# Optimization experiments

Measured on AMD Instinct MI355X. Metric: run time of the kernel, lower is better.

The kernel has to match this reference:

```python
import math
import jax, jax.numpy as jnp
from jax import lax
import numpy as np

D_MODEL = 2048
BATCH = 1
SEQ = 8192
DEPTH = 4

BRANCH_WIDTH = D_MODEL // 2
N_BRANCHES = 3
MLSTM_HEADS = 4
MLSTM_HEAD_DIM = BRANCH_WIDTH // MLSTM_HEADS
MLSTM_CHUNK = 128
N_MLSTM_GATES = 2 * 2 * MLSTM_HEADS
HYENA_WIDTH = BRANCH_WIDTH
HYENA_BANDS = 16
HYENA_EMB = 2 * HYENA_BANDS + 1
HYENA_FILTER_HIDDEN = 64
S5_WIDTH = BRANCH_WIDTH
S5_GROUP = 16
S5_GROUPS = S5_WIDTH // S5_GROUP
S5_STATE = 64
PEER_HEADS = 8
PEER_KEYS = 128
PEER_TOPK = 16
PEER_QDIM = 256
PEER_HALF = PEER_QDIM // 2
N_EXPERTS = PEER_KEYS * PEER_KEYS
PEER_BLOCK = 128
IN_COLS = 4 * BRANCH_WIDTH + N_MLSTM_GATES + 3 * HYENA_WIDTH + S5_WIDTH + N_BRANCHES * D_MODEL
ALPHA = (2 * DEPTH) ** 0.25
BETA = (8 * DEPTH) ** -0.25
LN_EPS = 1e-5
F32 = jnp.float32


def _layer_norm(x, g, b):
    xf = x.astype(F32)
    mu = xf.mean(-1, keepdims=True)
    var = jnp.square(xf - mu).mean(-1, keepdims=True)
    y = (xf - mu) * lax.rsqrt(var + LN_EPS)
    return (y * g.astype(F32) + b.astype(F32)).astype(x.dtype)


def _split_in(proj):
    sizes = (BRANCH_WIDTH,) * 4 + (N_MLSTM_GATES, 3 * HYENA_WIDTH, S5_WIDTH, N_BRANCHES * D_MODEL)
    idx = np.cumsum(sizes)[:-1].tolist()
    return jnp.split(proj, idx, axis=-1)


def _mlstm_chunk_step(carry, inp):
    c_state, n_state, m_state = carry
    q, k, v, log_i, log_f = inp
    L = q.shape[2]
    b = jnp.cumsum(log_f, axis=-1)
    tri = jnp.tril(jnp.ones((L, L), dtype=bool))
    log_d = jnp.where(tri, b[..., :, None] - b[..., None, :] + log_i[..., None, :], -jnp.inf)
    m_inter = b + m_state[..., None]
    m_t = jnp.maximum(m_inter, log_d.max(-1))
    inter = jnp.exp(m_inter - m_t)
    s = jnp.einsum('bhtd,bhsd->bhts', q, k) * jnp.exp(log_d - m_t[..., None])
    num = jnp.einsum('bhts,bhse->bhte', s, v) + inter[..., None] * jnp.einsum('bhtd,bhde->bhte', q, c_state)
    den = s.sum(-1) + inter * jnp.einsum('bhtd,bhd->bht', q, n_state)
    h = num / jnp.maximum(jnp.abs(den), jnp.exp(-m_t))[..., None]
    b_last = b[..., -1]
    log_w = b_last[..., None] - b + log_i
    m_new = jnp.maximum(b_last + m_state, log_w.max(-1))
    w = jnp.exp(log_w - m_new[..., None])
    decay = jnp.exp(b_last + m_state - m_new)
    c_new = decay[..., None, None] * c_state + jnp.einsum('bhs,bhsd,bhse->bhde', w, k, v)
    n_new = decay[..., None] * n_state + jnp.einsum('bhs,bhsd->bhd', w, k)
    return (c_new, n_new, m_new), h


def _mlstm_scan(q, k, v, log_i, log_f):
    bsz, nh, s, d = q.shape
    nc = s // MLSTM_CHUNK

    def chunks(t):
        t = t.reshape(bsz, nh, nc, MLSTM_CHUNK, *t.shape[3:])
        return jnp.moveaxis(t, 2, 0)

    init = (jnp.zeros((bsz, nh, d, d), F32), jnp.zeros((bsz, nh, d), F32), jnp.zeros((bsz, nh), F32))
    _, h = lax.scan(_mlstm_chunk_step, init, (chunks(q), chunks(k), chunks(v), chunks(log_i), chunks(log_f)))
    return jnp.moveaxis(h, 0, 2).reshape(bsz, nh, s, d)


def _mlstm_branch(q, k, v, o, gates, gate_bias, norm_gain):
    bsz, s, _ = q.shape

    def heads(t):
        return t.astype(F32).reshape(bsz, s, MLSTM_HEADS, MLSTM_HEAD_DIM).transpose(0, 2, 1, 3)

    qh, kh, vh = heads(q), heads(k) * (MLSTM_HEAD_DIM ** -0.5), heads(v)
    g = gates.astype(F32).reshape(bsz, s, 2, 2, MLSTM_HEADS) + gate_bias.astype(F32)
    g = jnp.moveaxis(g, 1, -1)
    log_i = g[:, :, 0]
    log_f = jax.nn.log_sigmoid(g[:, :, 1])
    h_fwd = _mlstm_scan(qh, kh, vh, log_i[:, 0], log_f[:, 0])

    def flip(t):
        return jnp.flip(t, axis=2)

    h_bwd = flip(_mlstm_scan(flip(qh), flip(kh), flip(vh), flip(log_i[:, 1]), flip(log_f[:, 1])))
    h = (h_fwd + h_bwd).transpose(0, 2, 1, 3)
    h = jax.nn.sigmoid(o.astype(F32)).reshape(bsz, s, MLSTM_HEADS, MLSTM_HEAD_DIM) * h
    mu = h.mean(-1, keepdims=True)
    var = jnp.square(h - mu).mean(-1, keepdims=True)
    h = ((h - mu) * lax.rsqrt(var + LN_EPS)).reshape(bsz, s, BRANCH_WIDTH) * norm_gain.astype(F32)
    return h.astype(q.dtype)


def _centred_short_conv(x, w, b):
    s = x.shape[1]
    xp = jnp.pad(x, ((0, 0), (1, 1), (0, 0)))
    return xp[:, :s] * w[0] + xp[:, 1:s + 1] * w[1] + xp[:, 2:] * w[2] + b


def _hyena_filters(seq_len, w1, b1, w2, b2, freq, w3, decay):
    pos = jnp.arange(seq_len, dtype=F32)
    t = pos / (seq_len - 1)
    bands = jnp.linspace(1e-4, HYENA_BANDS - 1, HYENA_BANDS, dtype=F32)
    ang = 2.0 * math.pi * pos[:, None] * bands[None, :] / seq_len
    feat = jnp.concatenate([t[:, None], jnp.cos(ang), -jnp.sin(ang)], axis=-1)
    freq = freq.astype(F32)
    h = jnp.sin(freq[0] * (feat @ w1.astype(F32) + b1.astype(F32)))
    h = jnp.sin(freq[1] * (h @ w2.astype(F32) + b2.astype(F32)))
    filt = (h @ w3.astype(F32)).reshape(seq_len, 2, HYENA_WIDTH)
    filt = filt * jnp.exp(-t[:, None, None] * jnp.abs(decay.astype(F32))[None])
    return filt / (jnp.sum(jnp.abs(filt), axis=0, keepdims=True) + 1e-6)


def _hyena_branch(p, conv_w, conv_b, w1, b1, w2, b2, freq, w3, decay, skip):
    seq_len = p.shape[1]
    u = _centred_short_conv(p, conv_w, conv_b)
    x0, x1, v = jnp.split(u, 3, axis=-1)
    z = (x1 * v).astype(F32)
    filt = _hyena_filters(seq_len, w1, b1, w2, b2, freq, w3, decay)
    two_sided = jnp.concatenate([filt[:, 0], jnp.zeros_like(filt[:1, 0]), jnp.flip(filt[1:, 1], axis=0)], axis=0)
    z_f = jnp.fft.rfft(z, n=2 * seq_len, axis=1)
    h_f = jnp.fft.rfft(two_sided, axis=0)
    y = jnp.fft.irfft(z_f * h_f[None], n=2 * seq_len, axis=1)[:, :seq_len]
    y = y + skip.astype(F32) * z
    return x0 * y.astype(x0.dtype)


def _ssm_combine(e1, e2):
    a1, b1 = e1
    a2, b2 = e2
    return a2 * a1, a2 * b1 + b2


def _s5_branch(u, lam_re, lam_im, log_step, b_re, b_im, c_re, c_im, skip):
    bsz, s, _ = u.shape
    ug = u.astype(F32).reshape(bsz, s, S5_GROUPS, S5_GROUP)
    lam = lax.complex(lam_re.astype(F32), lam_im.astype(F32))
    step = jnp.exp(log_step.astype(F32))[..., None]
    a_bar = jnp.exp(lam * step)
    b_mat = lax.complex(b_re.astype(F32), b_im.astype(F32))
    b_bar = ((a_bar - 1.0) / lam)[..., None] * b_mat
    c_mat = lax.complex(c_re.astype(F32), c_im.astype(F32))

    def run(d, reverse):
        bu = jnp.einsum('gpn,bsgn->bsgp', b_bar[d], ug)
        a = jnp.broadcast_to(a_bar[d], bu.shape)
        _, states = lax.associative_scan(_ssm_combine, (a, bu), reverse=reverse, axis=1)
        return jnp.einsum('gnp,bsgp->bsgn', c_mat[d], states).real

    y = run(0, False) + run(1, True) + skip.astype(F32).reshape(S5_GROUPS, S5_GROUP) * ug
    return y.reshape(bsz, s, S5_WIDTH).astype(u.dtype)


def _mixer(x, w_in, mlstm_gate_bias, mlstm_norm_gain, w_mlstm_out,
           hyena_conv_w, hyena_conv_b, hyena_w1, hyena_b1, hyena_w2, hyena_b2, hyena_freq, hyena_w3,
           hyena_decay, hyena_skip, w_hyena_out,
           s5_lambda_re, s5_lambda_im, s5_log_step, s5_b_re, s5_b_im, s5_c_re, s5_c_im, s5_skip, w_s5_glu,
           w_out):
    bsz, s, d = x.shape
    q, k, v, o, mg, hp, su, gate_pre = _split_in(x @ w_in)
    out_a = _mlstm_branch(q, k, v, o, mg, mlstm_gate_bias, mlstm_norm_gain) @ w_mlstm_out
    out_b = _hyena_branch(hp, hyena_conv_w, hyena_conv_b, hyena_w1, hyena_b1, hyena_w2, hyena_b2,
                          hyena_freq, hyena_w3, hyena_decay, hyena_skip) @ w_hyena_out
    s5y = _s5_branch(su, s5_lambda_re, s5_lambda_im, s5_log_step, s5_b_re, s5_b_im, s5_c_re, s5_c_im, s5_skip)
    glu_a, glu_g = jnp.split(s5y @ w_s5_glu, 2, axis=-1)
    out_c = glu_a * jax.nn.sigmoid(glu_g)
    g = jax.nn.sigmoid(gate_pre).reshape(bsz, s, N_BRANCHES, d)
    merged = g[:, :, 0] * out_a + g[:, :, 1] * out_b + g[:, :, 2] * out_c
    return merged @ w_out


def _peer(x, w_q, subkeys, u_tab, v_tab):
    bsz, s, d = x.shape
    t = x.reshape(bsz * s, d)
    n_tok = t.shape[0]
    q = (t @ w_q).astype(F32).reshape(n_tok, PEER_HEADS, 2, PEER_HALF)
    scores = jnp.einsum('thcd,hckd->thck', q, subkeys.astype(F32))
    top_v, top_i = lax.top_k(scores, PEER_TOPK)
    cand = top_v[:, :, 0, :, None] + top_v[:, :, 1, None, :]
    best_v, best_c = lax.top_k(cand.reshape(n_tok, PEER_HEADS, PEER_TOPK * PEER_TOPK), PEER_TOPK)
    i1 = jnp.take_along_axis(top_i[:, :, 0], best_c // PEER_TOPK, axis=-1)
    i2 = jnp.take_along_axis(top_i[:, :, 1], best_c % PEER_TOPK, axis=-1)
    expert = (i1 * PEER_KEYS + i2).reshape(n_tok, PEER_HEADS * PEER_TOPK)
    gate = jax.nn.softmax(best_v, axis=-1).reshape(n_tok, PEER_HEADS * PEER_TOPK)

    def block(args):
        xb, eb, gb = args
        act = jax.nn.gelu(jnp.einsum('td,ted->te', xb, u_tab[eb]).astype(F32))
        return jnp.einsum('te,ted->td', (act * gb).astype(xb.dtype), v_tab[eb])

    nb = n_tok // PEER_BLOCK
    out = lax.map(block, (t.reshape(nb, PEER_BLOCK, d),
                          expert.reshape(nb, PEER_BLOCK, -1),
                          gate.reshape(nb, PEER_BLOCK, -1)))
    return out.reshape(bsz, s, d)


def setup_inputs(seed: int = 0) -> dict:
    key = jax.random.key(seed)
    ks = iter(jax.random.split(key, 48))

    def nrm(shape, scale):
        return jax.random.normal(next(ks), shape, F32) * scale

    L = DEPTH
    ig = nrm((L, 2, MLSTM_HEADS), 0.1)
    fg = jnp.linspace(3.0, 6.0, MLSTM_HEADS, dtype=F32) + nrm((L, 2, MLSTM_HEADS), 0.1)
    min_decay = math.log(1e-2) / 1.5
    max_decay = math.log(1e-2) / 0.3
    deltas = jnp.linspace(min_decay, max_decay, HYENA_WIDTH, dtype=F32)
# ... rest of the reference not shown
```

## Files before the change

### kernel.hip

```cpp
#include <hip/hip_runtime.h>
#include <stdint.h>
#include <stdio.h>

#define DI __device__ __forceinline__
#define LAS __attribute__((address_space(3)))
typedef unsigned short bf16_t;
typedef short bf16x8 __attribute__((ext_vector_type(8)));
typedef float f32x4 __attribute__((ext_vector_type(4)));
typedef float f32x2 __attribute__((ext_vector_type(2)));
typedef f32x2 cf2;
__device__ __forceinline__ cf2 mk2(float a, float b) { cf2 r; r.x = a; r.y = b; return r; }
typedef unsigned u32x4 __attribute__((ext_vector_type(4)));
typedef unsigned u32x2 __attribute__((ext_vector_type(2)));

constexpr int T = 8192, DM = 2048, BW = 1024, NL = 4, NIN = 14352;
constexpr float ALPHA = 1.6817928305074290f;
constexpr float LN_EPS = 1e-5f;
constexpr int NTHREADS = 512;
constexpr int LDS_BYTES = 153600;

constexpr size_t al256(size_t x) { return (x + 255) & ~(size_t)255; }
constexpr size_t O_BAR  = 0;
constexpr size_t O_TW   = 16384;
constexpr size_t O_WIN1 = O_TW + 131072;
// ... 878 lines not shown
        float exc = __shfl_up(inc, 1); if (lane == 0) exc = -3.0e38f;
        const float M0 = fmaxf(mstate, fmaxf(exc, a0)), M1 = fmaxf(mstate, inc);
        av[2 * lane] = a0; av[2 * lane + 1] = a1; Mx[2 * lane] = M0; Mx[2 * lane + 1] = M1;
        inter[2 * lane] = expf(mstate - M0); inter[2 * lane + 1] = expf(mstate - M1);
        en[2 * lane] = expf(-(bb[2 * lane] + M0)); en[2 * lane + 1] = expf(-(bb[2 * lane + 1] + M1));
    }
    {
        const bf16_t* Kg = (const bf16_t*)(p.ws + O_K) + head * 256;
#pragma unroll
        for (int i = 0; i < 8; ++i) { const int idx = tid + 512 * i, s = idx >> 5, c16 = idx & 31; const int t = t_base + (dir ? 127 - s : s);
            *(LAS u32x4*)(Kl + s * MC_KS + c16 * 16) = *(const u32x4*)(Kg + (size_t)t * 1024 + c16 * 8); }
        if (tid < 256) nst[tid] = ((const float*)(p.ws + O_NST))[(size_t)item * 256 + tid];
    }
    __syncthreads();
    bf16x8 qa[8];
    { const int r = 16 * wid + rl, t = t_base + (dir ? 127 - r : r); const bf16_t* qr = (const bf16_t*)(p.ws + O_Q) + (size_t)t * 1024 + head * 256 + 8 * g;
#pragma unroll
      for (int kk = 0; kk < 8; ++kk) qa[kk] = *(const bf16x8*)(qr + 32 * kk); }
    { float s = 0.f;
#pragma unroll
      for (int kk = 0; kk < 8; ++kk) { const u32x4 w = __builtin_bit_cast(u32x4, qa[kk]);
#pragma unroll
          for (int e = 0; e < 4; ++e) s += bf_lo(w[e]) * nst[32 * kk + 8 * g + 2 * e] + bf_hi(w[e]) * nst[32 * kk + 8 * g + 2 * e + 1]; }
      s += __shfl_xor(s, 16); s += __shfl_xor(s, 32);
      if (g == 0) qn[wid * 16 + rl] = s; }
    float rs[4] = {0.f, 0.f, 0.f, 0.f};
    float Mr[4], ir[4];
#pragma unroll
    for (int j = 0; j < 4; ++j) { Mr[j] = Mx[16 * wid + 4 * g + j]; ir[j] = inter[16 * wid + 4 * g + j]; }
#pragma unroll
    for (int nt = 0; nt < 8; ++nt) if (nt <= wid + 1) {
        f32x4 st = (f32x4){0.f, 0.f, 0.f, 0.f};
        if (nt <= wid) {
#pragma unroll
            for (int kk = 0; kk < 8; ++kk) st = __builtin_amdgcn_mfma_f32_16x16x32_bf16(qa[kk], *(const LAS bf16x8*)(Kl + (16 * nt + rl) * MC_KS + kk * 64 + g * 16), st, 0, 0, 0);
            const int s = 16 * nt + rl; const float as = av[s];
#pragma unroll
            for (int j = 0; j < 4; ++j) { const int r = 16 * wid + 4 * g + j; const float v = (s <= r) ? st[j] * expf(as - Mr[j]) : 0.f; st[j] = v; rs[j] += v; }
        }
#pragma unroll
        for (int j = 0; j < 4; ++j) *(LAS bf16_t*)(Pw + (4 * g + j) * MC_PS + (16 * nt + rl) * 2) = (bf16_t)(pk_bf16(st[j], 0.f) & 0xffffu);
    }
#pragma unroll
    for (int j = 0; j < 4; ++j) { float v = rs[j]; v += __shfl_xor(v, 1); v += __shfl_xor(v, 2); v += __shfl_xor(v, 4); v += __shfl_xor(v, 8); rs[j] = v; }
    f32x4 acc[16];
    const bf16_t* CST = (const bf16_t*)(p.ws + O_CST) + (size_t)item * 65536;
#pragma unroll
    for (int hf = 0; hf < 2; ++hf) {
        __syncthreads();
#pragma unroll
        for (int i = 0; i < 8; ++i) { const int idx = tid + 512 * i, e = idx >> 5, c16 = idx & 31;
            *(LAS u32x4*)(Kl + e * MC_KS + c16 * 16) = *(const u32x4*)(CST + (size_t)(128 * hf + e) * 256 + c16 * 8); }
        __syncthreads();
#pragma unroll
        for (int n8 = 0; n8 < 8; ++n8) { const int n2 = 8 * hf + n8;
            acc[n2] = (f32x4){0.f, 0.f, 0.f, 0.f};
#pragma unroll
            for (int kk = 0; kk < 8; ++kk) acc[n2] = __builtin_amdgcn_mfma_f32_16x16x32_bf16(qa[kk], *(const LAS bf16x8*)(Kl + (16 * n8 + rl) * MC_KS + kk * 64 + g * 16), acc[n2], 0, 0, 0);
#pragma unroll
            for (int j = 0; j < 4; ++j) acc[n2][j] *= ir[j];
        }
    }
    __syncthreads();
    {
        const bf16_t* VT = (const bf16_t*)(p.ws + O_VT) + (size_t)head * 256 * T + t_base;
#pragma unroll
        for (int i = 0; i < 8; ++i) { const int idx = tid + 512 * i, e = idx >> 4, seg = idx & 15;
            u32x4 v = *(const u32x4*)(VT + (size_t)e * T + 8 * seg); int s0 = 8 * seg;
            if (dir) { v = (u32x4){__builtin_rotateleft32(v[3], 16), __builtin_rotateleft32(v[2], 16), __builtin_rotateleft32(v[1], 16), __builtin_rotateleft32(v[0], 16)}; s0 = 120 - 8 * seg; }
            *(LAS u32x4*)(Vl + e * MC_VS + s0 * 2) = v; }
    }
    __syncthreads();
    const int nks = (wid >> 1) + 1;
#pragma unroll
    for (int ks = 0; ks < 4; ++ks) if (ks < nks) {
        const bf16x8 pa = *(const LAS bf16x8*)(Pw + rl * MC_PS + ks * 64 + g * 16);
#pragma unroll
        for (int n2 = 0; n2 < 16; ++n2) acc[n2] = __builtin_amdgcn_mfma_f32_16x16x32_bf16(pa, *(const LAS bf16x8*)(Vl + (16 * n2 + rl) * MC_VS + ks * 64 + g * 16), acc[n2], 0, 0, 0);
    }
    float* HD = (float*)(p.ws + O_HDIR) + (size_t)dir * T * 1024 + head * 256;
#pragma unroll
    for (int j = 0; j < 4; ++j) { const int r = 16 * wid + 4 * g + j, t = t_base + (dir ? 127 - r : r);
        const float den = rs[j] + ir[j] * qn[wid * 16 + 4 * g + j]; const float dd = 1.0f / fmaxf(fabsf(den), en[r]);
#pragma unroll
        for (int n2 = 0; n2 < 16; ++n2) HD[(size_t)t * 1024 + 16 * n2 + rl] = acc[n2][j] * dd; }
    __syncthreads();
}
DI void mlstm_final(const Params& p, int l, int t, int lane) {
    const float* h0 = (const float*)(p.ws + O_HDIR) + (size_t)t * 1024 + 16 * lane; const float* h1 = h0 + (size_t)T * 1024;
    const bf16_t* o = (const bf16_t*)(p.ws + O_O) + (size_t)t * 1024 + 16 * lane; const float* gain = p.in[I_MNG] + l * 1024 + 16 * lane;
    float v[16];
    const u32x4 o0 = *(const u32x4*)o, o1 = *(const u32x4*)(o + 8);
#pragma unroll
    for (int q = 0; q < 4; ++q) { const f32x4 a = *(const f32x4*)(h0 + 4 * q), b = *(const f32x4*)(h1 + 4 * q);
#pragma unroll
        for (int e = 0; e < 4; ++e) v[4 * q + e] = a[e] + b[e]; }
#pragma unroll
    for (int q = 0; q < 4; ++q) { v[2 * q] *= sigmoidf_(bf_lo(o0[q])); v[2 * q + 1] *= sigmoidf_(bf_hi(o0[q])); v[8 + 2 * q] *= sigmoidf_(bf_lo(o1[q])); v[8 + 2 * q + 1] *= sigmoidf_(bf_hi(o1[q])); }
    float s = 0.f;
#pragma unroll
    for (int e = 0; e < 16; ++e) s += v[e];
    s += __shfl_xor(s, 1); s += __shfl_xor(s, 2); s += __shfl_xor(s, 4); s += __shfl_xor(s, 8);
    const float mu = s * (1.0f / 256.0f);
    float q2 = 0.f;
#pragma unroll
    for (int e = 0; e < 16; ++e) { v[e] -= mu; q2 += v[e] * v[e]; }
    q2 += __shfl_xor(q2, 1); q2 += __shfl_xor(q2, 2); q2 += __shfl_xor(q2, 4); q2 += __shfl_xor(q2, 8);
    const float rstd = rsqrtf(q2 * (1.0f / 256.0f) + LN_EPS);
    u32x4 w0, w1;
#pragma unroll
    for (int q = 0; q < 4; ++q) { w0[q] = pk_bf16(v[2 * q] * rstd * gain[2 * q], v[2 * q + 1] * rstd * gain[2 * q + 1]); w1[q] = pk_bf16(v[8 + 2 * q] * rstd * gain[8 + 2 * q], v[9 + 2 * q] * rstd * gain[9 + 2 * q]); }
    bf16_t* hn = (bf16_t*)(p.ws + O_HN) + (size_t)t * 1024 + 16 * lane;
    *(u32x4*)hn = w0; *(u32x4*)(hn + 8) = w1;
}

struct S5Coef { cf2 a; cf2 bbar[16]; };
DI void s5_coefs(const Params& p, int l, int dir, int g, int lane, S5Coef& c) {
    const size_t gi = ((size_t)l * 2 + dir) * 64 + g;
    const float step = expf(p.in[I_SLS][gi]);
    const float lr = p.in[I_SLR][gi * 64 + lane], lim = p.in[I_SLI][gi * 64 + lane];
    const float ar = lr * step, ai = lim * step;
    float sn, cs; sincosf(ai, &sn, &cs);
    const float ea = expf(ar);
    c.a = mk2(ea * cs, ea * sn);
    const float sh = sinf(0.5f * ai);
    const float nr = expm1f(ar) * cs - 2.0f * sh * sh, ni = ea * sn;
    const float inv = 1.0f / (lr * lr + lim * lim);
    const cf2 coef = mk2((nr * lr + ni * lim) * inv, (ni * lr - nr * lim) * inv);
    const float* br = p.in[I_SBR] + (gi * 64 + lane) * 16; const float* bi = p.in[I_SBI] + (gi * 64 + lane) * 16;
#pragma unroll
    for (int q = 0; q < 4; ++q) { const f32x4 r4 = *(const f32x4*)(br + 4 * q), i4 = *(const f32x4*)(bi + 4 * q);
#pragma unroll
        for (int e = 0; e < 4; ++e) c.bbar[4 * q + e] = cmul(coef, mk2(r4[e], i4[e])); }
}
DI void s5_prep_item(const Params& p, int item, LAS unsigned char* lds, int tid) {
    __syncthreads();
    const int l = item >> 6, g = item & 63;
    LAS cf2* Bb = (LAS cf2*)lds;
    LAS cf2* Cc = Bb + 2048;
    LAS cf2* Aa = Cc + 2048;
    LAS float* Kl = (LAS float*)(Aa + 128);
    if (tid < 128) { const int d = tid >> 6, pp = tid & 63; S5Coef cf; s5_coefs(p, l, d, g, pp, cf); Aa[tid] = cf.a;
#pragma unroll
        for (int m = 0; m < 16; ++m) Bb[tid * 16 + m] = cf.bbar[m]; }
#pragma unroll
    for (int i = 0; i < 4; ++i) { const int idx = tid + 512 * i, d = idx >> 10; const size_t gi = ((size_t)l * 2 + d) * 64 + g;
        Cc[idx] = mk2(p.in[I_SCR][gi * 1024 + (idx & 1023)], p.in[I_SCI][gi * 1024 + (idx & 1023)]); }
    __syncthreads();
    {
        const int d = tid >> 8, n = (tid >> 4) & 15, m = tid & 15;
        float Ka[16];
#pragma unroll
        for (int j = 0; j < 16; ++j) Ka[j] = 0.f;
        for (int pp = 0; pp < 64; ++pp) { cf2 z = cmul(Cc[(d * 16 + n) * 64 + pp], Bb[(d * 64 + pp) * 16 + m]); const cf2 a = Aa[d * 64 + pp];
#pragma unroll
            for (int j = 0; j < 16; ++j) { Ka[j] += z.x; z = cmul(z, a); } }
#pragma unroll
        for (int j = 0; j < 16; ++j) Kl[((d * 16 + j) * 16 + n) * 16 + m] = Ka[j];
    }
    __syncthreads();
    bf16_t* W = (bf16_t*)(p.ws + O_S5W) + ((size_t)l * 64 + g) * 256 * 512;
    bf16_t* E = (bf16_t*)(p.ws + O_S5E) + ((size_t)l * 64 + g) * 256 * 256;
    const float* skip = p.in[I_SSK] + l * 1024 + 16 * g;
#pragma unroll 1
    for (int i = 0; i < 64; ++i) { const int idx = tid + 512 * i, row = idx >> 7, k = (idx & 127) * 2, sr = row >> 4, n = row & 15, s2 = k >> 4, m = k & 15;
        float v0 = 0.f, v1 = 0.f;
        if (s2 <= sr) { v0 += Kl[((sr - s2) * 16 + n) * 16 + m]; v1 += Kl[((sr - s2) * 16 + n) * 16 + m + 1]; }
        if (s2 >= sr) { v0 += Kl[((16 + s2 - sr) * 16 + n) * 16 + m]; v1 += Kl[((16 + s2 - sr) * 16 + n) * 16 + m + 1]; }
        if (s2 == sr) { if (m == n) v0 += skip[n]; if (m + 1 == n) v1 += skip[n]; }
        *(unsigned*)(W + (size_t)row * 512 + k) = pk_bf16(v0, v1); }
#pragma unroll 1
    for (int i = 0; i < 4; ++i) { const int idx = tid + 512 * i, d = idx >> 10, n = (idx >> 6) & 15, pp = idx & 63;
        const cf2 a = Aa[d * 64 + pp]; cf2 z = cmul(Cc[(d * 16 + n) * 64 + pp], a);
#pragma unroll 1
        for (int e = 1; e <= 16; ++e) { const int sr = d == 0 ? e - 1 : 16 - e; bf16_t* w = W + (size_t)(sr * 16 + n) * 512 + 256 + d * 128 + pp;
            w[0] = (bf16_t)(pk_bf16(z.x, 0.f) & 0xffffu); w[64] = (bf16_t)(pk_bf16(-z.y, 0.f) & 0xffffu); z = cmul(z, a); } }
#pragma unroll 1
    for (int i = 0; i < 4; ++i) { const int idx = tid + 512 * i, d = idx >> 10, pp = (idx >> 4) & 63, m = idx & 15;
        const cf2 a = Aa[d * 64 + pp]; cf2 z = Bb[(d * 64 + pp) * 16 + m];
#pragma unroll 1
        for (int e = 0; e < 16; ++e) { const int s2 = d == 0 ? 15 - e : e; bf16_t* w = E + (size_t)(d * 128 + pp) * 256 + s2 * 16 + m;
            w[0] = (bf16_t)(pk_bf16(z.x, 0.f) & 0xffffu); w[(size_t)64 * 256] = (bf16_t)(pk_bf16(z.y, 0.f) & 0xffffu); z = cmul(z, a); } }
    __syncthreads();
}
template <int MODE>
DI void s5_mm(const Params& p, int l, int item, int tid) {
    constexpr int K = MODE ? 512 : 256;
    const int g = item >> 3, bt = item & 7, wid = __builtin_amdgcn_readfirstlane(tid >> 6), lane = tid & 63, fr = lane & 15, fq = lane >> 4;
    const int b0 = 64 * bt;
    const bf16_t* Ua = (const bf16_t*)(p.ws + O_SU) + ((size_t)g * 512 + b0 + fr) * 256 + 8 * fq;
    const bf16_t* Xa = (const bf16_t*)(p.ws + O_XIN) + ((size_t)g * 512 + b0 + fr) * 256 + 8 * fq;
    const bf16_t* Bw = (MODE ? (const bf16_t*)(p.ws + O_S5W) + ((size_t)l * 64 + g) * 256 * 512 : (const bf16_t*)(p.ws + O_S5E) + ((size_t)l * 64 + g) * 256 * 256) + (size_t)(32 * wid + fr) * K + 8 * fq;
    f32x4 acc[4][2];
#pragma unroll
    for (int r = 0; r < 4; ++r) { acc[r][0] = (f32x4){0.f, 0.f, 0.f, 0.f}; acc[r][1] = (f32x4){0.f, 0.f, 0.f, 0.f}; }
#pragma unroll 4
    for (int ks = 0; ks < K / 32; ++ks) {
        const bf16_t* ap = (ks < 8) ? Ua + 32 * ks : Xa + 32 * (ks - 8);
        const bf16x8 w0 = *(const bf16x8*)(Bw + 32 * ks), w1 = *(const bf16x8*)(Bw + (size_t)16 * K + 32 * ks);
#pragma unroll
        for (int r = 0; r < 4; ++r) { const bf16x8 af = *(const bf16x8*)(ap + (size_t)(16 * r) * 256);
            acc[r][0] = __builtin_amdgcn_mfma_f32_16x16x32_bf16(w0, af, acc[r][0], 0, 0, 0);
            acc[r][1] = __builtin_amdgcn_mfma_f32_16x16x32_bf16(w1, af, acc[r][1], 0, 0, 0); }
    }
    if (MODE == 0) {
#pragma unroll
        for (int r = 0; r < 4; ++r) { float* xe = (float*)(p.ws + O_XE) + ((size_t)g * 512 + b0 + 16 * r + fr) * 256 + 32 * wid + 4 * fq;
            *(f32x4*)xe = acc[r][0]; *(f32x4*)(xe + 16) = acc[r][1]; }
    } else {
#pragma unroll
        for (int r = 0; r < 4; ++r) { bf16_t* ys = (bf16_t*)(p.ws + O_YS) + (size_t)(16 * (b0 + 16 * r + fr) + 2 * wid) * 1024 + 16 * g + 4 * fq;
            *(u32x2*)ys = (u32x2){pk_bf16(acc[r][0][0], acc[r][0][1]), pk_bf16(acc[r][0][2], acc[r][0][3])};
            *(u32x2*)(ys + 1024) = (u32x2){pk_bf16(acc[r][1][0], acc[r][1][1]), pk_bf16(acc[r][1][2], acc[r][1][3])}; }
    }
}
DI void s5_scan(const Params& p, int l, int idx) {
    const int g = idx >> 7, d = (idx >> 6) & 1, pp = idx & 63;
    const size_t gi = ((size_t)l * 2 + d) * 64 + g;
    const float step = expf(p.in[I_SLS][gi]);
    const float ar = p.in[I_SLR][gi * 64 + pp] * step, ai = p.in[I_SLI][gi * 64 + pp] * step;
    float sn, cs; sincosf(ai, &sn, &cs); const float ea = expf(ar);
    cf2 a = mk2(ea * cs, ea * sn);
#pragma unroll
    for (int i = 0; i < 4; ++i) a = cmul(a, a);
    const float* __restrict__ xe = (const float*)(p.ws + O_XE) + (size_t)g * 512 * 256 + d * 128 + pp;
    bf16_t* __restrict__ xi = (bf16_t*)(p.ws + O_XIN) + (size_t)g * 512 * 256 + d * 128 + pp;
    cf2 X = mk2(0.f, 0.f);
#pragma unroll 1
    for (int i0 = 0; i0 < 512; i0 += 64) {
        float er[64], ei[64];
#pragma unroll
        for (int k = 0; k < 64; ++k) { const int b = d ? 511 - (i0 + k) : i0 + k; er[k] = xe[(size_t)b * 256]; ei[k] = xe[(size_t)b * 256 + 64]; }
#pragma unroll
        for (int k = 0; k < 64; ++k) { const int b = d ? 511 - (i0 + k) : i0 + k;
            xi[(size_t)b * 256] = (bf16_t)(pk_bf16(X.x, 0.f) & 0xffffu); xi[(size_t)b * 256 + 64] = (bf16_t)(pk_bf16(X.y, 0.f) & 0xffffu);
            X = cmul(a, X); X.x += er[k]; X.y += ei[k]; }
    }
}

template <int W>
DI void ln_store(float (&v)[32], const float* __restrict__ gam, const float* __restrict__ bet, float* dstf, bf16_t* dstb, int lane) {
    float s = 0.f;
#pragma unroll
    for (int i = 0; i < 32; ++i) s += v[i];
    const float mu = wave_sum(s) * (1.0f / 2048.0f);
    float q = 0.f;
#pragma unroll
    for (int i = 0; i < 32; ++i) { v[i] -= mu; q += v[i] * v[i]; }
    const float rstd = rsqrtf(wave_sum(q) * (1.0f / 2048.0f) + LN_EPS);
#pragma unroll
    for (int c = 0; c < 32 / W; ++c)
#pragma unroll
        for (int h = 0; h < W / 8; ++h) { const int o = 64 * W * c + W * lane + 8 * h, vi = W * c + 8 * h;
            const f32x4 g0 = *(const f32x4*)(gam + o), g1 = *(const f32x4*)(gam + o + 4), b0 = *(const f32x4*)(bet + o), b1 = *(const f32x4*)(bet + o + 4);
            f32x4 r0, r1;
#pragma unroll
            for (int e = 0; e < 4; ++e) { r0[e] = v[vi + e] * rstd * g0[e] + b0[e]; r1[e] = v[vi + 4 + e] * rstd * g1[e] + b1[e]; }
            *(f32x4*)(dstf + o) = r0; *(f32x4*)(dstf + o + 4) = r1;
            if (dstb) *(u32x4*)(dstb + o) = (u32x4){pk_bf16(r0[0], r0[1]), pk_bf16(r0[2], r0[3]), pk_bf16(r1[0], r1[1]), pk_bf16(r1[2], r1[3])}; }
}
template <int W>
DI void load_row32(const float* __restrict__ src, float (&v)[32], int lane) {
#pragma unroll
    for (int c = 0; c < 32 / W; ++c)
#pragma unroll
        for (int h = 0; h < W / 4; ++h) { const f32x4 a = *(const f32x4*)(src + 64 * W * c + W * lane + 4 * h);
#pragma unroll
            for (int e = 0; e < 4; ++e) v[W * c + 4 * h + e] = a[e]; }
}

constexpr int PB = 8;
DI void load_ln_row16(const float* __restrict__ src, const float* __restrict__ gam, const float* __restrict__ bet, float (&v)[32], int lane) {
    load_row32<16>(src, v, lane);
    float s = 0.f;
#pragma unroll
    for (int i = 0; i < 32; ++i) s += v[i];
    const float mu = wave_sum(s) * (1.0f / 2048.0f);
    float q = 0.f;
#pragma unroll
    for (int i = 0; i < 32; ++i) { v[i] -= mu; q += v[i] * v[i]; }
    const float rstd = rsqrtf(wave_sum(q) * (1.0f / 2048.0f) + LN_EPS);
#pragma unroll
    for (int c = 0; c < 2; ++c)
#pragma unroll
        for (int h = 0; h < 4; ++h) { const int o = 1024 * c + 16 * lane + 4 * h; const f32x4 g = *(const f32x4*)(gam + o), b = *(const f32x4*)(bet + o);
#pragma unroll
            for (int e = 0; e < 4; ++e) v[16 * c + 4 * h + e] = v[16 * c + 4 * h + e] * rstd * g[e] + b[e]; }
}
DI unsigned f2ord(float f) { const unsigned u = __float_as_uint(f); return (u & 0x80000000u) ? ~u : (u | 0x80000000u); }
DI float ord2f(unsigned k) { const unsigned u = (k & 0x80000000u) ? (k & 0x7fffffffu) : ~k; return __uint_as_float(u); }
#define INS16(L, key) do { unsigned k_ = (key); _Pragma("unroll") for (int q_ = 0; q_ < 16; ++q_) { const unsigned mx_ = max(L[q_], k_); k_ = min(L[q_], k_); L[q_] = mx_; } } while (0)
#define CE16(A, a, b) do { const unsigned hi_ = max(A[a], A[b]), lo_ = min(A[a], A[b]); A[a] = hi_; A[b] = lo_; } while (0);
#define SORT16_DESC(N) do { CE16(N,0,1) CE16(N,2,3) CE16(N,4,5) CE16(N,6,7) CE16(N,8,9) CE16(N,10,11) CE16(N,12,13) CE16(N,14,15) CE16(N,0,2) CE16(N,1,3) CE16(N,4,6) CE16(N,5,7) CE16(N,8,10) CE16(N,9,11) CE16(N,12,14) CE16(N,13,15) CE16(N,1,2) CE16(N,5,6) CE16(N,9,10) CE16(N,13,14) CE16(N,0,4) CE16(N,1,5) CE16(N,2,6) CE16(N,3,7) CE16(N,8,12) CE16(N,9,13) CE16(N,10,14) CE16(N,11,15) CE16(N,2,4) CE16(N,3,5) CE16(N,10,12) CE16(N,11,13) CE16(N,1,2) CE16(N,3,4) CE16(N,5,6) CE16(N,9,10) CE16(N,11,12) CE16(N,13,14) CE16(N,0,8) CE16(N,1,9) CE16(N,2,10) CE16(N,3,11) CE16(N,4,12) CE16(N,5,13) CE16(N,6,14) CE16(N,7,15) CE16(N,4,8) CE16(N,5,9) CE16(N,6,10) CE16(N,7,11) CE16(N,2,4) CE16(N,3,5) CE16(N,6,8) CE16(N,7,9) CE16(N,10,12) CE16(N,11,13) CE16(N,1,2) CE16(N,3,4) CE16(N,5,6) CE16(N,7,8) CE16(N,9,10) CE16(N,11,12) CE16(N,13,14) } while (0)
DI float gelu_tanh(float x) { const float z = 0.7978845608028654f * (x + 0.044715f * x * x * x); const float th = 1.0f - 2.0f / (__expf(2.0f * z) + 1.0f); return 0.5f * x * (1.0f + th); }
DI void peer_item(const Params& p, int l, int item, const float* __restrict__ gam, const float* __restrict__ bet, float* outf, bf16_t* outb, LAS unsigned char* lds, int tid_in) {
    __syncthreads();
    int tid = tid_in; asm volatile("" : "+v"(tid));
    const int t0 = item * 32, wid = __builtin_amdgcn_readfirstlane(tid >> 6), lane = tid & 63;
    LAS unsigned* TK = (LAS unsigned*)lds;
    LAS unsigned* EXI = TK + 32 * 16 * 16;
    LAS float* EXG = (LAS float*)(EXI + 32 * 128);
    LAS float* CO = EXG + 32 * 128 + wid * 128;
    {
        {
            const unsigned char* scb = p.ws + O_SCT + (size_t)t0 * 2;
            u32x4 ch[16];
#pragma unroll
            for (int i = 0; i < 16; ++i) { const int c = i * 512 + tid; ch[i] = *(const u32x4*)(scb + (size_t)(c >> 2) * (SCT_LD * 2) + (c & 3) * 16); }
#pragma unroll
            for (int i = 0; i < 16; ++i) { const int c = i * 512 + tid; *(LAS u32x4*)(lds + c * 16) = ch[i]; }
        }
        __syncthreads();
        const int tl = tid & 31, hc = tid >> 5;
        const LAS unsigned short* sc = (const LAS unsigned short*)lds + (hc * 128) * 32 + tl;
        unsigned L[16];
#pragma unroll
        for (int q = 0; q < 16; ++q) L[q] = 0u;
        unsigned R[16];
#pragma unroll
        for (int q = 0; q < 16; ++q) R[q] = (unsigned)sc[q * 32];
#pragma unroll 1
        for (int kb = 0; kb < 128; kb += 16) {
            unsigned N[16];
#pragma unroll
            for (int q = 0; q < 16; ++q) { const float v = __uint_as_float(R[q] << 16); N[q] = (f2ord(v) & ~127u) | (unsigned)(127 - kb - q); }
            if (kb < 112) {
#pragma unroll
                for (int q = 0; q < 16; ++q) R[q] = (unsigned)sc[(kb + 16 + q) * 32];
            }
            SORT16_DESC(N);
#pragma unroll
            for (int q = 0; q < 16; ++q) L[q] = max(L[q], N[15 - q]);
#pragma unroll
            for (int k = 8; k >= 1; k >>= 1)
#pragma unroll
                for (int q = 0; q < 16; ++q) if ((q & k) == 0) CE16(L, q, q + k);
        }
        __syncthreads();
#pragma unroll
        for (int q = 0; q < 16; ++q) TK[(tl * 16 + hc) * 16 + q] = L[q];
    }
    __syncthreads();
    if (tid < 256) {
        const int tl = tid & 31, h = tid >> 5;
        LAS unsigned* A = TK + (tl * 16 + 2 * h) * 16; LAS unsigned* B = A + 16;
        float fa[16], fb[16];
#pragma unroll
        for (int i = 0; i < 16; ++i) { fa[i] = ord2f(A[i] & ~127u); fb[i] = ord2f(B[i] & ~127u); }
        unsigned W[16];
#pragma unroll
        for (int q = 0; q < 16; ++q) W[q] = 0u;
#pragma unroll
        for (int i = 0; i < 16; ++i)
#pragma unroll
            for (int j = 0; j < 16; ++j) if ((i + 1) * (j + 1) <= 16) INS16(W, (f2ord(fa[i] + fb[j]) & ~255u) | (unsigned)(255 - (i * 16 + j)));
        const float vmax = ord2f(W[0] & ~255u);
        float ex[16], sum = 0.f;
#pragma unroll
        for (int r = 0; r < 16; ++r) { ex[r] = __expf(ord2f(W[r] & ~255u) - vmax); sum += ex[r]; }
        const float rs = 1.0f / sum;
#pragma unroll
        for (int r = 0; r < 16; ++r) { const unsigned c = 255u - (W[r] & 255u); const unsigned i1 = 127u - (A[c >> 4] & 127u), i2 = 127u - (B[c & 15u] & 127u);
            EXI[tl * 128 + h * 16 + r] = i1 * 128u + i2; EXG[tl * 128 + h * 16 + r] = ex[r] * rs; }
    }
    __syncthreads();
    const unsigned char* U8 = p.ws + O_U16; const unsigned char* V8 = p.ws + O_V16;
    const float* US = (const float*)(p.ws + O_U16 + (size_t)16384 * 2048); const float* VS = (const float*)(p.ws + O_V16 + (size_t)16384 * 2048);
#pragma unroll 1
    for (int ti = 0; ti < 4; ++ti) {
        const int tl = 4 * wid + ti, t = t0 + tl;
        int ln = lane; asm volatile("" : "+v"(ln));
        {
            const unsigned id0 = EXI[tl * 128 + ln], id1 = EXI[tl * 128 + 64 + ln]; const float g0 = EXG[tl * 128 + ln], g1 = EXG[tl * 128 + 64 + ln];
            int r0 = 0, r1 = 0;
#pragma unroll 8
            for (int j = 0; j < 128; ++j) { const unsigned o = EXI[tl * 128 + j];
                r0 += (o < id0 || (o == id0 && j < ln)) ? 1 : 0; r1 += (o < id1 || (o == id1 && j < ln + 64)) ? 1 : 0; }
            __builtin_amdgcn_wave_barrier();
            EXI[tl * 128 + r0] = id0; EXG[tl * 128 + r0] = g0; EXI[tl * 128 + r1] = id1; EXG[tl * 128 + r1] = g1;
            __builtin_amdgcn_wave_barrier();
        }
        {
            float xf[32]; load_ln_row16((const float*)(p.ws + O_Y1) + (size_t)t * DM, p.in[I_L1G] + l * DM, p.in[I_L1B] + l * DM, xf, ln);
            { LAS float* xn = EXG + 32 * 128 + 8 * 128 + wid * 2048;
#pragma unroll
              for (int c = 0; c < 2; ++c)
#pragma unroll
                  for (int h = 0; h < 4; ++h) *(LAS f32x4*)(xn + 1024 * c + 16 * ln + 4 * h) = (f32x4){xf[16 * c + 4 * h], xf[16 * c + 4 * h + 1], xf[16 * c + 4 * h + 2], xf[16 * c + 4 * h + 3]}; }
            f32x2 xp[16];
#pragma unroll
            for (int i = 0; i < 16; ++i) { xp[i].x = xf[2 * i]; xp[i].y = xf[2 * i + 1]; }
            const int eo = ((ln >> 5) & 1) * 4 + ((ln >> 4) & 1) * 2 + ((ln >> 3) & 1);
#pragma unroll 1
            for (int e0 = 0; e0 < 128; e0 += 8) {
                u32x4 ur[8][2];
#pragma unroll
                for (int k = 0; k < 8; ++k) { const unsigned id = EXI[tl * 128 + e0 + k]; const unsigned char* row = U8 + (size_t)id * 2048 + 16 * ln;
                    ur[k][0] = *(const u32x4*)row; ur[k][1] = *(const u32x4*)(row + 1024); }
                const unsigned ido = EXI[tl * 128 + e0 + eo]; const float sco = US[ido], gto = EXG[tl * 128 + e0 + eo];
                float d[8];
#pragma unroll
                for (int k = 0; k < 8; ++k) { f32x2 s2 = (f32x2){0.f, 0.f};
#pragma unroll
                    for (int c = 0; c < 2; ++c)
#pragma unroll
                        for (int e = 0; e < 4; ++e) { const f32x2 lo = __builtin_amdgcn_cvt_pk_f32_fp8(ur[k][c][e], false), hi = __builtin_amdgcn_cvt_pk_f32_fp8(ur[k][c][e], true);
                            s2 += lo * xp[8 * c + 2 * e]; s2 += hi * xp[8 * c + 2 * e + 1]; }
                    d[k] = s2.x + s2.y; }
                float q4[4], q2[2];
#pragma unroll
                for (int k = 0; k < 4; ++k) { const float snd = (ln & 32) ? d[k] : d[k + 4], kp = (ln & 32) ? d[k + 4] : d[k]; q4[k] = kp + __shfl_xor(snd, 32); }
#pragma unroll
                for (int k = 0; k < 2; ++k) { const float snd = (ln & 16) ? q4[k] : q4[k + 2], kp = (ln & 16) ? q4[k + 2] : q4[k]; q2[k] = kp + __shfl_xor(snd, 16); }
                float v = ((ln & 8) ? q2[1] : q2[0]) + __shfl_xor((ln & 8) ? q2[0] : q2[1], 8);
                v += __shfl_xor(v, 4); v += __shfl_xor(v, 2); v += __shfl_xor(v, 1);
                if ((ln & 7) == 0) CO[e0 + eo] = gelu_tanh(v * sco) * gto;
            }
        }
        __builtin_amdgcn_wave_barrier();
        float acc[32];
#pragma unroll
        for (int i = 0; i < 32; ++i) acc[i] = 0.f;
#pragma unroll 1
        for (int e0 = 0; e0 < 128; e0 += PB) {
            u32x4 vr[PB][2]; float cf[PB];
#pragma unroll
            for (int k = 0; k < PB; ++k) { const unsigned id = EXI[tl * 128 + e0 + k]; const unsigned char* row = V8 + (size_t)id * 2048 + 16 * ln;
                vr[k][0] = *(const u32x4*)row; vr[k][1] = *(const u32x4*)(row + 1024); cf[k] = VS[id] * CO[e0 + k]; }
#pragma unroll
            for (int k = 0; k < PB; ++k)
#pragma unroll
                for (int c = 0; c < 2; ++c)
#pragma unroll
                    for (int e = 0; e < 4; ++e) { const f32x2 lo = __builtin_amdgcn_cvt_pk_f32_fp8(vr[k][c][e], false), hi = __builtin_amdgcn_cvt_pk_f32_fp8(vr[k][c][e], true);
                        acc[16 * c + 4 * e] += cf[k] * lo.x; acc[16 * c + 4 * e + 1] += cf[k] * lo.y; acc[16 * c + 4 * e + 2] += cf[k] * hi.x; acc[16 * c + 4 * e + 3] += cf[k] * hi.y; }
        }
        {
            const LAS float* xn = EXG + 32 * 128 + 8 * 128 + wid * 2048;
#pragma unroll
            for (int c = 0; c < 2; ++c)
#pragma unroll
                for (int h = 0; h < 4; ++h) { const f32x4 xv = *(const LAS f32x4*)(xn + 1024 * c + 16 * ln + 4 * h);
#pragma unroll
                    for (int e = 0; e < 4; ++e) acc[16 * c + 4 * h + e] += ALPHA * xv[e]; }
        }
        ln_store<16>(acc, gam, bet, outf + (size_t)t * DM, outb ? outb + (size_t)t * DM : nullptr, ln);
        __builtin_amdgcn_wave_barrier();
    }
    __syncthreads();
}

DI void peer_row_fp8_cvt(float (&v)[32], unsigned char* __restrict__ dst, float* __restrict__ inv_scale, int row, int lane) {
    float m = 0.f;
#pragma unroll
    for (int i = 0; i < 32; ++i) m = fmaxf(m, fabsf(v[i]));
    m = wave_max(m);
    int ex = 0; if (m > 0.f) ex = (int)floorf(log2f(448.0f / m));
    ex = ex > 100 ? 100 : (ex < -100 ? -100 : ex);
    float sc = ldexpf(1.0f, ex); if (m * sc > 448.0f) { sc *= 0.5f; ex -= 1; }
#pragma unroll
    for (int c = 0; c < 2; ++c) { u32x4 w;
#pragma unroll
        for (int e = 0; e < 4; ++e) { unsigned x = 0u; x = __builtin_amdgcn_cvt_pk_fp8_f32(v[16 * c + 4 * e] * sc, v[16 * c + 4 * e + 1] * sc, x, false);
            x = __builtin_amdgcn_cvt_pk_fp8_f32(v[16 * c + 4 * e + 2] * sc, v[16 * c + 4 * e + 3] * sc, x, true); w[e] = x; }
        *(u32x4*)(dst + (size_t)row * 2048 + 1024 * c + 16 * lane) = w; }
    if (lane == 0) inv_scale[row] = ldexpf(1.0f, -ex);
}
DI void peer_rows_fp8(const float* __restrict__ src, unsigned char* __restrict__ dst, float* __restrict__ inv_scale, int row0, int lane) {
    float va[32], vb[32];
    load_row32<16>(src + (size_t)row0 * DM, va, lane); load_row32<16>(src + (size_t)(row0 + 1) * DM, vb, lane);
    peer_row_fp8_cvt(va, dst, inv_scale, row0, lane); peer_row_fp8_cvt(vb, dst, inv_scale, row0 + 1, lane);
}

template <int MASK>
DI void prologue_a(LAS unsigned char* lds, const int wid_s_) {
    {
        PHASE_ARGS(p, tid)
        if (MASK & 1) for (int it = bid; it < NL * TC_PER_LAYER; it += G) tconv_dispatch(p, it, (LAS float*)lds, tid);
        if (MASK & 1) for (int i = gtid; i < NL * 16 * 2048; i += gthreads) { const int l = i >> 15, j = (i >> 11) & 15, k = i & 2047; const float wv = p.in[I_WIN][((size_t)l * DM + k) * NIN + 4096 + j]; ((float*)(ws + O_WGT))[i] = wv; ((bf16_t*)(ws + O_WGB))[i] = (bf16_t)(pk_bf16(wv, 0.f) & 0xffffu); }
        if (MASK & 2) for (int it = bid; it < 1024; it += G) ws_item(p, it, tid);
        if (MASK & 4) for (int it = bid; it < NL * 64; it += G) s5_prep_item(p, it, lds, tid);
        if (MASK & 8) for (int it = gwave; it < NL * 8192; it += gwaves) hid2_item(p, it, lane);
        if (MASK & 8) for (int k = gtid; k < FN; k += gthreads) { float s, c; sincospif(-2.0f * (float)k / 16384.0f, &s, &c); ((cf2*)(ws + O_TW))[k] = mk2(c, s); }
        if (MASK & 8) for (int i = gtid; i < T * DM / 8; i += gthreads) { const f32x4 a = *(const f32x4*)(p.in[I_X] + (size_t)i * 8), b = *(const f32x4*)(p.in[I_X] + (size_t)i * 8 + 4);
            *(u32x4*)((bf16_t*)(ws + O_XB) + (size_t)i * 8) = (u32x4){pk_bf16(a[0], a[1]), pk_bf16(a[2], a[3]), pk_bf16(b[0], b[1]), pk_bf16(b[2], b[3])}; }
    }
}

template <int l>
DI void layer_body(LAS unsigned char* lds, const int wid_s_) {
#pragma unroll 1
        for (int rep_ = 0; rep_ < R_INP; ++rep_)
        {
        {
            PHASE_ARGS(p, tid)
            pg8::StaticOrder S1; S1.init(T, 10240, G, bid);
            pg8::gemm_phase(lds, pg8::Gemm{(const bf16_t*)(ws + O_XB), (const bf16_t*)(ws + O_WIN1) + (size_t)l * 10240 * 2048, T, 10240, 2048}, S1,
                            pg8::EpiIn1{(bf16_t*)(ws + O_Q), (bf16_t*)(ws + O_K), (bf16_t*)(ws + O_O), (bf16_t*)(ws + O_G), (bf16_t*)(ws + O_SU)}, tid);
        }
        {
            PHASE_ARGS(p, tid)
            pg8::StaticOrder S2; S2.init(4096, T, G, bid);
            pg8::gemm_phase(lds, pg8::Gemm{(const bf16_t*)(ws + O_WIN2) + (size_t)l * 4096 * 2048, (const bf16_t*)(ws + O_XB), 4096, T, 2048}, S2,
                            pg8::EpiIn2{(bf16_t*)(ws + O_VT), (bf16_t*)(ws + O_HPT)}, tid);
        }
        {
            PHASE_ARGS(p, tid)
            __syncthreads();
            LAS float* part = (LAS float*)lds;
            const int fr = lane & 15, fq = lane >> 4, tile = 2 * bid + (wid >> 2), kq = wid & 3;
            if (tile < T / 16) {
                const bf16_t* xa = (const bf16_t*)(ws + O_XB) + (size_t)(16 * tile + fr) * DM + 512 * kq + 8 * fq;
                const bf16_t* wb = (const bf16_t*)(ws + O_WGB) + ((size_t)l * 16 + fr) * 2048 + 512 * kq + 8 * fq;
                f32x4 acc = (f32x4){0.f, 0.f, 0.f, 0.f};
#pragma unroll
                for (int ks = 0; ks < 16; ++ks) acc = __builtin_amdgcn_mfma_f32_16x16x32_bf16(*(const bf16x8*)(xa + 32 * ks), *(const bf16x8*)(wb + 32 * ks), acc, 0, 0, 0);
#pragma unroll
                for (int j = 0; j < 4; ++j) part[(wid * 16 + 4 * fq + j) * 16 + fr] = acc[j];
            }
            __syncthreads();
            if (kq == 0 && tile < T / 16) {
#pragma unroll
                for (int j = 0; j < 4; ++j) { const int o = ((4 * fq + j) * 16 + fr); const int w0 = wid * 256;
                    ((float*)(ws + O_MG))[(size_t)(16 * tile + 4 * fq + j) * 16 + fr] = (part[w0 + o] + part[w0 + 256 + o]) + (part[w0 + 512 + o] + part[w0 + 768 + o]); }
            }
            __syncthreads();
        }
        }
        GRID_BARRIER();
#pragma unroll 1
        for (int rep_ = 0; rep_ < R_LOC; ++rep_)
        {
#pragma unroll 1
        for (int r2_ = 0; r2_ < R_LA; ++r2_)
        { PHASE_ARGS(p, tid) for (int it = bid; it < 512; it += G) mlstm_passA(p, l, it, lds, tid); }
#pragma unroll 1
        for (int r2_ = 0; r2_ < R_LH; ++r2_)
        { PHASE_ARGS(p, tid) for (int it = bid; it < 512; it += G) hyena_item(p, l, it, lds, tid); }
#pragma unroll 1
        for (int r2_ = 0; r2_ < R_LS; ++r2_)
        { PHASE_ARGS(p, tid) for (int it = bid; it < 512; it += G) s5_mm<0>(p, l, it, tid); }
        }
        GRID_BARRIER();
#pragma unroll 1
        for (int rep_ = 0; rep_ < R_SCAN; ++rep_)
        {
            PHASE_ARGS(p, tid)
            for (int it = bid; it < 2048; it += G) yh_transpose_item(p, it, lds, tid);
            mlstm_passB(p, gtid, gthreads, bid, tid);
            const float* pu = p.in[I_PU] + (size_t)l * 16384 * DM; const float* pv = p.in[I_PV] + (size_t)l * 16384 * DM;
            for (int bb = bid; bb < 256; bb += G) {
                if (wid == 0) { if (lane < 32) s5_scan(p, l, bb * 32 + lane); }
                else for (int r2 = bb * 64 + wid - 1; r2 < bb * 64 + 64; r2 += 7) {
                    if (r2 < 8192) peer_rows_fp8(pu, ws + O_U16, (float*)(ws + O_U16 + (size_t)16384 * 2048), 2 * r2, lane);
                    else peer_rows_fp8(pv, ws + O_V16, (float*)(ws + O_V16 + (size_t)16384 * 2048), 2 * (r2 - 8192), lane);
                }
            }
        }
        GRID_BARRIER();
#pragma unroll 1
        for (int rep_ = 0; rep_ < R_OUT; ++rep_)
        {
#pragma unroll 1
        for (int r2_ = 0; r2_ < R_OM; ++r2_)
        { PHASE_ARGS(p, tid) for (int it = bid; it < 512; it += G) mlstm_passC(p, l, it, lds, tid); }
#pragma unroll 1
        for (int r2_ = 0; r2_ < R_OS; ++r2_)
        { PHASE_ARGS(p, tid) for (int it = bid; it < 512; it += G) s5_mm<1>(p, l, it, tid); }
        }
        GRID_BARRIER();
#pragma unroll 1
        for (int rep_ = 0; rep_ < R_FIN; ++rep_)
        { PHASE_ARGS(p, tid) for (int t = gwave; t < T; t += gwaves) mlstm_final(p, l, t, lane); }
        GRID_BARRIER();
        {
            PHASE_ARGS(p, tid)
            pg8::BranchOrder Sb; Sb.base.init(T, 2048, G, bid);
            Sb.A0 = (const bf16_t*)(ws + O_HN); Sb.A1 = (const bf16_t*)(ws + O_YH); Sb.A2 = (const bf16_t*)(ws + O_YS);
            Sb.B0 = (const bf16_t*)(ws + O_WA) + (size_t)l * 2048 * 1024; Sb.B1 = (const bf16_t*)(ws + O_WB) + (size_t)l * 2048 * 1024; Sb.B2 = (const bf16_t*)(ws + O_WC) + (size_t)l * 4096 * 1024;
            pg8::gemm_phase(lds, pg8::Gemm{Sb.A0, Sb.B0, T, 2048, 1024}, Sb,
                            pg8::EpiBranchAll{(const bf16_t*)(ws + O_G), (bf16_t*)(ws + O_MRG), (bf16_t*)(ws + O_MRG) + (size_t)T * DM, (bf16_t*)(ws + O_MRGB)}, tid);
        }
        GRID_BARRIER();
#pragma unroll 1
        for (int rep_ = 0; rep_ < R_WOUT; ++rep_)
        {
            PHASE_ARGS(p, tid)
            const float* xcur = l == 0 ? p.in[I_X] : (const float*)(ws + O_XF);
            pg8::StaticOrder So; So.init(T, 2048, G, bid);
            pg8::gemm_phase(lds, pg8::Gemm{(const bf16_t*)(ws + O_MRGB), (const bf16_t*)(ws + O_WO) + (size_t)l * 2048 * 2048, T, 2048, 2048}, So, pg8::EpiWout{xcur, (float*)(ws + O_Y1), (bf16_t*)(ws + O_Y1B), (float*)(ws + O_STAT)}, tid);
        }
        GRID_BARRIER();
#pragma unroll 1
        for (int rep_ = 0; rep_ < R_SC; ++rep_)
        {
            PHASE_ARGS(p, tid)
            pg8::StaticOrder Ss; Ss.init(2048, T, G, bid);
            LAS float* MS = (LAS float*)(lds + 131072);
            { pg8::Unit u0; __syncthreads();
              if (Ss.next(0, u0) && tid < 256) { const float* st = (const float*)(ws + O_STAT) + (size_t)(u0.pn * 256 + tid) * 64; float s1 = 0.f, s2 = 0.f;
#pragma unroll
                  for (int i = 0; i < 16; ++i) { const f32x4 v = *(const f32x4*)(st + 4 * i); s1 += v[0] + v[2]; s2 += v[1] + v[3]; }
                  const float mu = s1 * (1.0f / 2048.0f), var = fmaxf(s2 * (1.0f / 2048.0f) - mu * mu, 0.f);
                  MS[2 * tid] = mu; MS[2 * tid + 1] = rsqrtf(var + LN_EPS); }
              __syncthreads(); }
            pg8::gemm_phase(lds, pg8::Gemm{(const bf16_t*)(ws + O_WS) + (size_t)l * 2048 * 2048, (const bf16_t*)(ws + O_Y1B), 2048, T, 2048}, Ss,
                            pg8::EpiScore{(bf16_t*)(ws + O_SCT), (const float*)(ws + O_C1) + l * 2048, (const float*)(ws + O_C2) + l * 2048, MS}, tid);
        }
        GRID_BARRIER();
#pragma unroll 1
        for (int rep_ = 0; rep_ < R_PEER; ++rep_)
        {
            PHASE_ARGS(p, tid)
            float* outf = l == NL - 1 ? p.out : (float*)(ws + O_XF); bf16_t* outb = l == NL - 1 ? nullptr : (bf16_t*)(ws + O_XB);
            for (int it = bid; it < T / 32; it += G) peer_item(p, l, it, p.in[I_L2G] + l * DM, p.in[I_L2B] + l * DM, outf, outb, lds, tid);
        }
        if (l < NL - 1) GRID_BARRIER();
    }

__global__ void __launch_bounds__(512, 2) mega(Params p_unused) {
    extern __shared__ __attribute__((aligned(16))) unsigned char smem[];
    LAS unsigned char* lds = (LAS unsigned char*)smem;
    const int wid_s_ = __builtin_amdgcn_readfirstlane((int)threadIdx.x >> 6);
    {
        volatile LAS unsigned* xbw = (volatile LAS unsigned*)(lds + LDS_BYTES - 16);
        if (threadIdx.x == 0) { xbw[0] = 0u; xbw[1] = 0u; xbw[2] = 0u; xbw[3] = 0u; }
        __syncthreads();
        PHASE_ARGS(p, tid) xcd_barrier_post((unsigned*)(p.ws + O_BAR));
    }

    prologue_a<15>(lds, wid_s_);
#ifdef PRO_DUP_MASK
    prologue_a<PRO_DUP_MASK>(lds, wid_s_);
#endif
    GRID_BARRIER();
    {
        PHASE_ARGS(p, tid)
        for (int it = bid; it < NL * 64; it += G) ftap_item(p, it, tid);
    }
    {
        PHASE_ARGS(p, tid)
        for (int i = gtid; i < NL * 2048; i += gthreads) {
            const float* a1 = (const float*)(ws + O_C1P) + (size_t)i * 128; const float* a2 = (const float*)(ws + O_C2P) + (size_t)i * 128; float s1 = 0.f, s2 = 0.f;
#pragma unroll 4
            for (int k = 0; k < 32; ++k) { const f32x4 u = *(const f32x4*)(a1 + 4 * k), v = *(const f32x4*)(a2 + 4 * k); s1 += (u[0] + u[1]) + (u[2] + u[3]); s2 += (v[0] + v[1]) + (v[2] + v[3]); }
            ((float*)(ws + O_C1))[i] = s1; ((float*)(ws + O_C2))[i] = s2; }
    }
    GRID_BARRIER();
#pragma unroll 1
    for (int rep_ = 0; rep_ < R_PROB; ++rep_)
    {
        PHASE_ARGS(p, tid)
        for (int it = bid; it < NL * 512; it += G) filt_item(p, it, lds, tid);
    }
    GRID_BARRIER();

    layer_body<0>(lds, wid_s_);
    layer_body<1>(lds, wid_s_);
    layer_body<2>(lds, wid_s_);
    layer_body<3>(lds, wid_s_);
}

extern "C" void kernel_launch(void* const* d_in, const int* in_sizes, int n_in, void* d_out, int out_size, void* d_ws, size_t ws_size, hipStream_t stream) {
    static int grid = 0;
    if (!grid) {
        int dev = 0, cus = 0, per_cu = 0;
        hipGetDevice(&dev);
        hipDeviceGetAttribute(&cus, hipDeviceAttributeMultiprocessorCount, dev);
        hipFuncSetAttribute((const void*)mega, hipFuncAttributeMaxDynamicSharedMemorySize, LDS_BYTES);
        hipOccupancyMaxActiveBlocksPerMultiprocessor(&per_cu, mega, NTHREADS, LDS_BYTES);
        if (per_cu < 1) { fprintf(stderr, "mega: occupancy query says 0 blocks per CU\n"); per_cu = 1; }
        grid = cus;
    }
    if (ws_size < WS_NEED || n_in < 34) { fprintf(stderr, "kernel_launch: workspace too small (%zu < %zu) or inputs missing\n", ws_size, (size_t)WS_NEED); return; }
    hipMemsetAsync((unsigned char*)d_ws + O_BAR, 0, 16384, stream);
    Params p{};
    for (int i = 0; i < 34; ++i) p.in[i] = (const float*)d_in[i];
    p.out = (float*)d_out; p.ws = (unsigned char*)d_ws;
    hipLaunchKernelGGL(mega, dim3(grid), dim3(NTHREADS), LDS_BYTES, stream, p);
}
```

Before: 7.586 ms.

## Read PEER scores directly from global and keep residual in registers

The PEER top-k stage now reads the transposed score columns straight from global memory instead of first staging them into LDS with a block-wide copy and barrier. The normalized input row used for the residual is no longer spilled to LDS and reloaded. Instead it is prescaled by ALPHA and used directly as the accumulator for the down-projection, via packed f32x2 FMAs. Block-wide __syncthreads are added inside the per-token loop in place of wave barriers, which adds synchronization and strided global loads in exchange for less LDS traffic.

Result: faster. 7.396 ms (-2.5%).

```diff
diff --git a/kernel.hip b/kernel.hip
--- a/kernel.hip
+++ b/kernel.hip
@@ -1204,23 +1204,14 @@
     LAS float* EXG = (LAS float*)(EXI + 32 * 128);
     LAS float* CO = EXG + 32 * 128 + wid * 128;
     {
-        {
-            const unsigned char* scb = p.ws + O_SCT + (size_t)t0 * 2;
-            u32x4 ch[16];
-#pragma unroll
-            for (int i = 0; i < 16; ++i) { const int c = i * 512 + tid; ch[i] = *(const u32x4*)(scb + (size_t)(c >> 2) * (SCT_LD * 2) + (c & 3) * 16); }
-#pragma unroll
-            for (int i = 0; i < 16; ++i) { const int c = i * 512 + tid; *(LAS u32x4*)(lds + c * 16) = ch[i]; }
-        }
-        __syncthreads();
         const int tl = tid & 31, hc = tid >> 5;
-        const LAS unsigned short* sc = (const LAS unsigned short*)lds + (hc * 128) * 32 + tl;
+        const bf16_t* sc = (const bf16_t*)(p.ws + O_SCT) + (size_t)(hc * 128) * SCT_LD + t0 + tl;
         unsigned L[16];
 #pragma unroll
         for (int q = 0; q < 16; ++q) L[q] = 0u;
         unsigned R[16];
 #pragma unroll
-        for (int q = 0; q < 16; ++q) R[q] = (unsigned)sc[q * 32];
+        for (int q = 0; q < 16; ++q) R[q] = (unsigned)sc[(size_t)q * SCT_LD];
 #pragma unroll 1
         for (int kb = 0; kb < 128; kb += 16) {
             unsigned N[16];
@@ -1228,7 +1219,7 @@
             for (int q = 0; q < 16; ++q) { const float v = __uint_as_float(R[q] << 16); N[q] = (f2ord(v) & ~127u) | (unsigned)(127 - kb - q); }
             if (kb < 112) {
 #pragma unroll
-                for (int q = 0; q < 16; ++q) R[q] = (unsigned)sc[(kb + 16 + q) * 32];
+                for (int q = 0; q < 16; ++q) R[q] = (unsigned)sc[(size_t)(kb + 16 + q) * SCT_LD];
             }
             SORT16_DESC(N);
 #pragma unroll
@@ -1238,7 +1229,6 @@
 #pragma unroll
                 for (int q = 0; q < 16; ++q) if ((q & k) == 0) CE16(L, q, q + k);
         }
-        __syncthreads();
 #pragma unroll
         for (int q = 0; q < 16; ++q) TK[(tl * 16 + hc) * 16 + q] = L[q];
     }
@@ -1271,6 +1261,7 @@
 #pragma unroll 1
     for (int ti = 0; ti < 4; ++ti) {
         const int tl = 4 * wid + ti, t = t0 + tl;
+        if (ti) __syncthreads();
         int ln = lane; asm volatile("" : "+v"(ln));
         {
             const unsigned id0 = EXI[tl * 128 + ln], id1 = EXI[tl * 128 + 64 + ln]; const float g0 = EXG[tl * 128 + ln], g1 = EXG[tl * 128 + 64 + ln];
@@ -1282,14 +1273,9 @@
             EXI[tl * 128 + r0] = id0; EXG[tl * 128 + r0] = g0; EXI[tl * 128 + r1] = id1; EXG[tl * 128 + r1] = g1;
             __builtin_amdgcn_wave_barrier();
         }
+        f32x2 xp[16];
         {
             float xf[32]; load_ln_row16((const float*)(p.ws + O_Y1) + (size_t)t * DM, p.in[I_L1G] + l * DM, p.in[I_L1B] + l * DM, xf, ln);
-            { LAS float* xn = EXG + 32 * 128 + 8 * 128 + wid * 2048;
-#pragma unroll
-              for (int c = 0; c < 2; ++c)
-#pragma unroll
-                  for (int h = 0; h < 4; ++h) *(LAS f32x4*)(xn + 1024 * c + 16 * ln + 4 * h) = (f32x4){xf[16 * c + 4 * h], xf[16 * c + 4 * h + 1], xf[16 * c + 4 * h + 2], xf[16 * c + 4 * h + 3]}; }
-            f32x2 xp[16];
 #pragma unroll
             for (int i = 0; i < 16; ++i) { xp[i].x = xf[2 * i]; xp[i].y = xf[2 * i + 1]; }
             const int eo = ((ln >> 5) & 1) * 4 + ((ln >> 4) & 1) * 2 + ((ln >> 3) & 1);
@@ -1318,11 +1304,10 @@
                 v += __shfl_xor(v, 4); v += __shfl_xor(v, 2); v += __shfl_xor(v, 1);
                 if ((ln & 7) == 0) CO[e0 + eo] = gelu_tanh(v * sco) * gto;
             }
-        }
-        __builtin_amdgcn_wave_barrier();
-        float acc[32];
-#pragma unroll
-        for (int i = 0; i < 32; ++i) acc[i] = 0.f;
+#pragma unroll
+            for (int i = 0; i < 16; ++i) { xp[i] = xp[i] * ALPHA; asm volatile("" : "+v"(xp[i])); }
+        }
+        __syncthreads();
 #pragma unroll 1
         for (int e0 = 0; e0 < 128; e0 += PB) {
             u32x4 vr[PB][2]; float cf[PB];
@@ -1335,17 +1320,11 @@
                 for (int c = 0; c < 2; ++c)
 #pragma unroll
                     for (int e = 0; e < 4; ++e) { const f32x2 lo = __builtin_amdgcn_cvt_pk_f32_fp8(vr[k][c][e], false), hi = __builtin_amdgcn_cvt_pk_f32_fp8(vr[k][c][e], true);
-                        acc[16 * c + 4 * e] += cf[k] * lo.x; acc[16 * c + 4 * e + 1] += cf[k] * lo.y; acc[16 * c + 4 * e + 2] += cf[k] * hi.x; acc[16 * c + 4 * e + 3] += cf[k] * hi.y; }
-        }
-        {
-            const LAS float* xn = EXG + 32 * 128 + 8 * 128 + wid * 2048;
-#pragma unroll
-            for (int c = 0; c < 2; ++c)
-#pragma unroll
-                for (int h = 0; h < 4; ++h) { const f32x4 xv = *(const LAS f32x4*)(xn + 1024 * c + 16 * ln + 4 * h);
-#pragma unroll
-                    for (int e = 0; e < 4; ++e) acc[16 * c + 4 * h + e] += ALPHA * xv[e]; }
-        }
+                        const f32x2 c2 = (f32x2){cf[k], cf[k]}; xp[8 * c + 2 * e] += c2 * lo; xp[8 * c + 2 * e + 1] += c2 * hi; }
+        }
+        float acc[32];
+#pragma unroll
+        for (int i = 0; i < 16; ++i) { acc[2 * i] = xp[i].x; acc[2 * i + 1] = xp[i].y; }
         ln_store<16>(acc, gam, bet, outf + (size_t)t * DM, outb ? outb + (size_t)t * DM : nullptr, ln);
         __builtin_amdgcn_wave_barrier();
     }
```
